# Performance work log

Hardware: AMD Instinct MI355X
Metric: run time of the kernel (lower is better)

The kernel has to match this reference:

```python
"""Hybrid decoder trunk: DEPTH layers of a single pre-norm mixer sub-layer with three parallel
causal token mixers (xLSTM mLSTM, FoX forgetting attention, multi-scale causal pooling), merged by
per-channel sigmoid gates (Griffin-style), followed by one output projection and a residual add.
A final RMSNorm closes the trunk.

Input  x: (BATCH, SEQ, D_MODEL) float32
Output  : (BATCH, SEQ, D_MODEL)
"""
import jax, jax.numpy as jnp
from jax import lax
import numpy as np

D_MODEL = 1024
BATCH = 2
SEQ = 8192
DEPTH = 2

ML_HEADS = 4
ML_WIDTH = D_MODEL
ML_HEAD_DIM = ML_WIDTH // ML_HEADS
ML_CHUNK = 64
CONV_WIDTH = 4
FOX_HEADS = 8
FOX_WIDTH = D_MODEL
FOX_HEAD_DIM = FOX_WIDTH // FOX_HEADS
Q_BLOCK = 128
POOL_GROUPS = 4
POOL_WIDTH = D_MODEL
POOL_GROUP_DIM = POOL_WIDTH // POOL_GROUPS
POOL_WINDOWS = (2, 4, 8, 16)
N_BRANCH = 3
EPS = 1e-6

SPLIT_SIZES = ((ML_WIDTH,) * 5 + (ML_HEADS,) * 2 + (FOX_WIDTH,) * 4 + (FOX_HEADS,)
               + (POOL_WIDTH,) * 2 + (N_BRANCH * D_MODEL,))
N_IN = sum(SPLIT_SIZES)
SPLIT_POINTS = tuple(np.cumsum(SPLIT_SIZES)[:-1].tolist())


def rmsnorm(x, g):
    xf = x.astype(jnp.float32)
    r = lax.rsqrt(jnp.mean(xf * xf, axis=-1, keepdims=True) + EPS)
    return (xf * r).astype(x.dtype) * g


def causal_depthwise_conv(x, w):
    K = w.shape[0]
    S = x.shape[1]
    xp = jnp.pad(x, ((0, 0), (K - 1, 0), (0, 0)))
    out = xp[:, 0:S] * w[0]
    for kk in range(1, K):
        out = out + xp[:, kk:kk + S] * w[kk]
    return out


def mlstm_chunkwise(q, k, v, i_pre, f_pre):
    """Stabilised mLSTM, chunkwise-parallel. q,k,v: (B,S,H,dh); i_pre,f_pre: (B,S,H).
    Returns h: (B,S,H,dh) float32 (before output gate)."""
    B, S, H, dh = q.shape
    L = ML_CHUNK
    nc = S // L
    q = q.astype(jnp.float32) * (dh ** -0.5)
    k = k.astype(jnp.float32)
    v = v.astype(jnp.float32)
    log_f = jax.nn.log_sigmoid(f_pre.astype(jnp.float32))
    i_g = i_pre.astype(jnp.float32)

    def to_chunks(a):
        a = a.reshape((B, nc, L, H) + a.shape[3:])
        return jnp.moveaxis(a, (1, 3), (0, 2))

    tri = jnp.tril(jnp.ones((L, L), dtype=bool))

    def step(carry, inp):
        C, n, m = carry
        qc, kc, vc, ic, fc = inp
        b = jnp.cumsum(fc, axis=-1)
        D = b[..., :, None] - b[..., None, :] + ic[..., None, :]
        D = jnp.where(tri, D, -jnp.inf)
        inter = b + m[..., None]
        m_t = jnp.maximum(inter, jnp.max(D, axis=-1))
        w_inter = jnp.exp(inter - m_t)
        P = jnp.exp(D - m_t[..., None]) * jnp.einsum('bhtd,bhsd->bhts', qc, kc)
        num = (w_inter[..., None] * jnp.einsum('bhvk,bhtk->bhtv', C, qc)
               + jnp.einsum('bhts,bhsv->bhtv', P, vc))
        den = w_inter * jnp.einsum('bhk,bhtk->bht', n, qc) + jnp.sum(P, axis=-1)
        h = num / jnp.maximum(jnp.abs(den), jnp.exp(-m_t))[..., None]
        bL = b[..., -1]
        dec = bL[..., None] - b + ic
        m_new = jnp.maximum(bL + m, jnp.max(dec, axis=-1))
        w_s = jnp.exp(dec - m_new[..., None])
        w_old = jnp.exp(bL + m - m_new)
        C_new = w_old[..., None, None] * C + jnp.einsum('bhsv,bhsk->bhvk', vc * w_s[..., None], kc)
        n_new = w_old[..., None] * n + jnp.einsum('bhs,bhsk->bhk', w_s, kc)
        return (C_new, n_new, m_new), h

    init = (jnp.zeros((B, H, dh, dh), jnp.float32),
            jnp.zeros((B, H, dh), jnp.float32),
            jnp.zeros((B, H), jnp.float32))
    _, hs = lax.scan(step, init, (to_chunks(q), to_chunks(k), to_chunks(v),
                                  to_chunks(i_g), to_chunks(log_f)))
    hs = jnp.moveaxis(hs, (0, 2), (1, 3))
    return hs.reshape(B, S, H, dh)


def forgetting_attention(q, k, v, f_pre):
    """FoX causal softmax attention with cumulative log-forget bias, swept in 128-query blocks.
    q,k,v: (B,S,H,dh); f_pre: (B,S,H). Returns (B,S,H,dh)."""
    B, S, H, dh = q.shape
    scale = dh ** -0.5
    q = jnp.moveaxis(q, 2, 1)
    k = jnp.moveaxis(k, 2, 1)
    v = jnp.moveaxis(v, 2, 1)
    F = jnp.moveaxis(jnp.cumsum(jax.nn.log_sigmoid(f_pre.astype(jnp.float32)), axis=1), 2, 1)
    k_pos = jnp.arange(S)

    def block(i):
        start = i * Q_BLOCK
        qb = lax.dynamic_slice_in_dim(q, start, Q_BLOCK, axis=2)
        Fb = lax.dynamic_slice_in_dim(F, start, Q_BLOCK, axis=2)
        s = (jnp.einsum('bhqd,bhkd->bhqk', qb, k).astype(jnp.float32) * scale
             + Fb[..., :, None] - F[..., None, :])
        q_pos = start + jnp.arange(Q_BLOCK)
        s = jnp.where(k_pos[None, :] <= q_pos[:, None], s, -jnp.inf)
        p = jax.nn.softmax(s, axis=-1).astype(v.dtype)
        return jnp.einsum('bhqk,bhkd->bhqd', p, v)

    out = lax.map(block, jnp.arange(S // Q_BLOCK))
    out = jnp.moveaxis(out, 0, 2).reshape(B, H, S, dh)
    return jnp.moveaxis(out, 1, 2)


def multiscale_pool(u, pool_w, pool_scale):
    """Causal multi-scale pooling: group g averages a trailing window POOL_WINDOWS[g]
    (cumulative-sum form) minus the token itself, then a per-group linear map and a
    per-channel scale. u: (B,S,POOL_WIDTH)."""
    B, S, W = u.shape
    uf = u.astype(jnp.float32)
    cs = jnp.concatenate([jnp.zeros((B, 1, W), jnp.float32), jnp.cumsum(uf, axis=1)], axis=1)
    cs = cs.reshape(B, S + 1, POOL_GROUPS, POOL_GROUP_DIM)
    ug = uf.reshape(B, S, POOL_GROUPS, POOL_GROUP_DIM)
    t = jnp.arange(S)[:, None]
    win = jnp.array(POOL_WINDOWS, dtype=jnp.int32)[None, :]
    lo = jnp.maximum(t + 1 - win, 0)
    g_idx = jnp.arange(POOL_GROUPS)[None, :]
    win_sum = cs[:, 1:] - cs[:, lo, g_idx]
    cnt = jnp.minimum(t + 1, win).astype(jnp.float32)
    d = win_sum / cnt[None, :, :, None] - ug
    y = jnp.einsum('bsgc,gcd->bsgd', d, pool_w.astype(jnp.float32)).reshape(B, S, W)
    return (y * pool_scale).astype(u.dtype)


def hybrid_layer(x, norm_g, w_in, conv_w, ml_bi, ml_bf, ml_norm_g, fox_bf,
                 pool_w, pool_scale, w_branch, w_out):
    B, S, _ = x.shape
    h = rmsnorm(x, norm_g)
    proj = jnp.einsum('bsd,dn->bsn', h, w_in)
    (aq, ak, av, ao, az, ai, af, bq, bk, bv, bz, bf, cu, cz, gates) = jnp.split(proj, SPLIT_POINTS, axis=-1)

    qk = jax.nn.silu(causal_depthwise_conv(jnp.concatenate([aq, ak], axis=-1), conv_w))
    aq, ak = jnp.split(qk, 2, axis=-1)
    hA = mlstm_chunkwise(aq.reshape(B, S, ML_HEADS, ML_HEAD_DIM),
                         ak.reshape(B, S, ML_HEADS, ML_HEAD_DIM),
                         av.reshape(B, S, ML_HEADS, ML_HEAD_DIM),
                         ai + ml_bi, af + ml_bf)
    hA = hA * lax.rsqrt(jnp.mean(hA * hA, axis=-1, keepdims=True) + EPS)
    yA = (hA.reshape(B, S, ML_WIDTH).astype(x.dtype) * ml_norm_g
          * jax.nn.sigmoid(ao) * jax.nn.silu(az))

    hB = forgetting_attention(bq.reshape(B, S, FOX_HEADS, FOX_HEAD_DIM),
                              bk.reshape(B, S, FOX_HEADS, FOX_HEAD_DIM),
                              bv.reshape(B, S, FOX_HEADS, FOX_HEAD_DIM),
                              bf + fox_bf)
    yB = hB.reshape(B, S, FOX_WIDTH) * jax.nn.silu(bz)

    yC = multiscale_pool(cu, pool_w, pool_scale) * jax.nn.silu(cz)

    ys = jnp.stack([yA, yB, yC], axis=2)
    yb = jnp.einsum('bsnw,nwd->bsnd', ys, w_branch)
    g = jax.nn.sigmoid(gates.reshape(B, S, N_BRANCH, D_MODEL))
    merged = jnp.sum(g * yb, axis=2)
    return x + jnp.einsum('bsd,de->bse', merged, w_out)


def setup_inputs(seed: int = 0) -> dict:
    key = jax.random.key(seed)
    ks = jax.random.split(key, 16)
    f32 = jnp.float32
    nrm = lambda k, shape: jax.random.normal(k, shape, f32)
    x = nrm(ks[0], (BATCH, SEQ, D_MODEL))
    norm_g = 1.0 + 0.02 * nrm(ks[1], (DEPTH, D_MODEL))
    w_in = nrm(ks[2], (DEPTH, D_MODEL, N_IN)) * D_MODEL ** -0.5
    conv_w = nrm(ks[3], (DEPTH, CONV_WIDTH, 2 * ML_WIDTH)) * CONV_WIDTH ** -0.5
    ml_bi = 0.1 * nrm(ks[4], (DEPTH, ML_HEADS))
    ml_bf = jnp.linspace(3.0, 6.0, ML_HEADS, dtype=f32)[None, :] + 0.1 * nrm(ks[5], (DEPTH, ML_HEADS))
    ml_norm_g = 1.0 + 0.02 * nrm(ks[6], (DEPTH, ML_WIDTH))
    fox_bf = jnp.linspace(0.0, 4.0, FOX_HEADS, dtype=f32)[None, :] + 0.1 * nrm(ks[7], (DEPTH, FOX_HEADS))
    pool_w = nrm(ks[8], (DEPTH, POOL_GROUPS, POOL_GROUP_DIM, POOL_GROUP_DIM)) * POOL_GROUP_DIM ** -0.5
    pool_scale = 1.0 + 0.02 * nrm(ks[9], (DEPTH, POOL_WIDTH))
    w_branch = nrm(ks[10], (DEPTH, N_BRANCH, ML_WIDTH, D_MODEL)) * ML_WIDTH ** -0.5
    w_out = nrm(ks[11], (DEPTH, D_MODEL, D_MODEL)) * D_MODEL ** -0.5
    final_g = 1.0 + 0.02 * nrm(ks[12], (D_MODEL,))
    return {"x": x, "norm_g": norm_g, "w_in": w_in, "conv_w": conv_w, "ml_bi": ml_bi,
            "ml_bf": ml_bf, "ml_norm_g": ml_norm_g, "fox_bf": fox_bf, "pool_w": pool_w,
            "pool_scale": pool_scale, "w_branch": w_branch, "w_out": w_out, "final_g": final_g}


def reference(x, norm_g, w_in, conv_w, ml_bi, ml_bf, ml_norm_g, fox_bf,
              pool_w, pool_scale, w_branch, w_out, final_g):
    for l in range(DEPTH):
        x = hybrid_layer(x, norm_g[l], w_in[l], conv_w[l], ml_bi[l], ml_bf[l], ml_norm_g[l],
                         fox_bf[l], pool_w[l], pool_scale[l], w_branch[l], w_out[l])
    return rmsnorm(x, final_g)
```

## Files before the change

kernel.hip:

```cpp
#include <hip/hip_runtime.h>
#include <hip/hip_cooperative_groups.h>
#include <cstdio>
#include <cstdint>
namespace cg = cooperative_groups;

#ifndef MK_MULTI
#define MK_MULTI 0
#endif

namespace pg8 {
#define PG8_LAS __attribute__((address_space(3)))
typedef unsigned short bf16_t;
typedef short bf16x8 __attribute__((ext_vector_type(8)));
typedef float f32x4 __attribute__((ext_vector_type(4)));
typedef unsigned u32x4 __attribute__((ext_vector_type(4)));
constexpr int BM = 256, BK = 64, HALF = 128, HTB = HALF * BK * 2  , STAGE_BYTES = 8 * HTB, NXCD = 8, WGM = 8;

__host__ __device__ __forceinline__ int lds_byte(int r, int c) { const int st = (r >> 4) * 2 + (c >> 5), rr = r & 15, cc = c & 31, ob = rr * 64 + cc * 2; return st * 1024 + (ob ^ (((ob >> 9) & 1) << 5)); }
__host__ __device__ __forceinline__ void stage_rc(int b, int& R, int& C) { const int st = b / 1024, sb = b % 1024, swz = sb ^ (((sb >> 9) & 1) << 5); R = (st >> 1) * 16 + swz / 64; C = (st & 1) * 32 + (swz % 64) / 2; }
__host__ __device__ __forceinline__ int perm32(int rho) { const int n = rho >> 4, i = rho & 15; return 8 * (i >> 2) + 4 * n + (i & 3); }

struct Unit { int pm, pn, z; };
struct Gemm { const bf16_t* A; const bf16_t* Bt; int lda, ldb, K; };

// ... 131 lines not shown
#define LAS __attribute__((address_space(3)))

constexpr int M = 16384, S = 8192, D = 1024, NIN = 14352;
constexpr size_t PLANE = (size_t)M * D * 2;
constexpr float EPS = 1e-6f, LOG2E = 1.4426950408889634f;
constexpr size_t MiB = 1048576;
constexpr size_t OFF_WT1 = 12 * PLANE, OFF_WT1B = OFF_WT1 + 18 * MiB, OFF_WT2 = OFF_WT1B + 10 * MiB, OFF_WT3 = OFF_WT2 + 6 * MiB,
    OFF_HALO = OFF_WT3 + 2 * MiB, OFF_GATES = OFF_HALO + 3 * MiB, OFF_A2 = OFF_GATES + MiB, OFF_M2 = OFF_A2 + 262144, OFF_EM = OFF_M2 + 262144,
    OFF_WK = OFF_EM + 262144, OFF_F2 = OFF_WK + 262144, OFF_MP2 = OFF_F2 + 524288, OFF_NST = OFF_MP2 + 4096, OFF_KN2 = OFF_NST + 65536, OFF_QCTR = OFF_KN2 + 256, OFF_END = OFF_QCTR + 256;
constexpr size_t OFF_CST = OFF_WT1;
constexpr int LDS_BYTES = 143360;
constexpr int NPH = 21;
#ifndef ATTNMASK
#define ATTNMASK 3
#endif
#ifndef PHMASK
#define PHMASK 0x7ff
#endif

struct Args { const float* in[13]; float* out; unsigned char* ws; int ph_lo, ph_hi; };

__device__ __forceinline__ float bf2f(unsigned b) { return __uint_as_float(b << 16); }
__device__ __forceinline__ float bflo(unsigned w) { return __uint_as_float(w << 16); }
__device__ __forceinline__ float bfhi(unsigned w) { return __uint_as_float(w & 0xffff0000u); }
__device__ __forceinline__ unsigned pk2(float lo, float hi) { return pg8::cvt_pk_bf16(lo, hi); }
__device__ __forceinline__ float wave_sum(float v) {
#pragma unroll
    for (int o = 32; o; o >>= 1) v += __shfl_xor(v, o);
    return v; }
__device__ __forceinline__ float sigm(float x) { return 1.f / (1.f + __expf(-x)); }
__device__ __forceinline__ float silu(float x) { return x / (1.f + __expf(-x)); }
__device__ __forceinline__ float logsig(float x) { return fminf(x, 0.f) - log1pf(expf(-fabsf(x))); }
__device__ __forceinline__ int crow(int r, int hi) { return (r & 3) + 8 * (r >> 2) + 4 * hi; }

struct SchedStd {
// ... 148 lines not shown
#pragma unroll
      for (int j = 0; j < 8; ++j) v[j] = scr[(kc * 8 + j) * 65 + n];
      u32x4 w; w.x = pk2(v[0], v[1]); w.y = pk2(v[2], v[3]); w.z = pk2(v[4], v[5]); w.w = pk2(v[6], v[7]);
      *(u32x4*)(dst + (size_t)n * 1024 + kc * 8) = w; }
    __syncthreads();
}

__device__ __forceinline__ void phase_prep(const Args& a, int l, LAS unsigned char* lds, int tid) {
    unsigned char* ws = a.ws;
    const float* w_in = a.in[2] + (size_t)l * D * NIN;
    const float* w_br = a.in[10] + (size_t)l * 3 * D * D;
    const float* w_out = a.in[11] + (size_t)l * D * D;
    const float* pool_w = a.in[8] + (size_t)l * 4 * 256 * 256;
    const float* pool_s = a.in[9] + (size_t)l * D;
    LAS float* scr = (LAS float*)lds;
    for (int it = blockIdx.x; it < 17 * 256; it += gridDim.x) {
        const int id = it >> 8, nt = (it & 255) >> 4, kt = it & 15;
        const float* src; int pitch; bf16_t* dst;
        if (id < 9)       { src = w_in + (size_t)(kt * 64) * NIN + g1_srccol(id) + nt * 64; pitch = NIN; dst = (bf16_t*)(ws + OFF_WT1) + (size_t)(id * 1024 + nt * 64) * 1024 + kt * 64; }
        else if (id < 13) { const int q = id - 9; const int prow = (q == 0) ? 0 : q + 1; const int col = (q == 0) ? 10256 : 11280 + (q - 1) * 1024;
                            src = w_in + (size_t)(kt * 64) * NIN + col + nt * 64; pitch = NIN; dst = (bf16_t*)(ws + OFF_WT1B) + (size_t)(prow * 1024 + nt * 64) * 1024 + kt * 64; }
        else if (id < 16) { const int n = id - 13; src = w_br + (size_t)n * D * D + (size_t)(kt * 64) * D + nt * 64; pitch = D; dst = (bf16_t*)(ws + OFF_WT2) + (size_t)(n * 1024 + nt * 64) * 1024 + kt * 64; }
        else              { src = w_out + (size_t)(kt * 64) * D + nt * 64; pitch = D; dst = (bf16_t*)(ws + OFF_WT3) + (size_t)(nt * 64) * 1024 + kt * 64; }
        transpose_tile(src, pitch, dst, scr, tid);
    }
    for (int it = blockIdx.x; it < 256; it += gridDim.x) {
        const int g = it >> 6, kt = (it & 63) >> 2, dt = it & 3;
        LAS float* As = scr; LAS float* Bs = scr + 64 * 65;
        float acc[8];
#pragma unroll
        for (int j = 0; j < 8; ++j) acc[j] = 0.f;
        for (int cc = 0; cc < 4; ++cc) {
#pragma unroll
            for (int i = 0; i < 2; ++i) { const int r = (tid >> 4) + 32 * i, c4 = tid & 15;
                const f32x4 va = *(const f32x4*)(w_in + (size_t)(kt * 64 + r) * NIN + 9232 + g * 256 + cc * 64 + c4 * 4);
                As[r * 65 + c4 * 4 + 0] = va[0]; As[r * 65 + c4 * 4 + 1] = va[1]; As[r * 65 + c4 * 4 + 2] = va[2]; As[r * 65 + c4 * 4 + 3] = va[3];
                const f32x4 vb = *(const f32x4*)(pool_w + (size_t)(g * 256 + cc * 64 + r) * 256 + dt * 64 + c4 * 4);
                Bs[r * 64 + c4 * 4 + 0] = vb[0]; Bs[r * 64 + c4 * 4 + 1] = vb[1]; Bs[r * 64 + c4 * 4 + 2] = vb[2]; Bs[r * 64 + c4 * 4 + 3] = vb[3]; }
            __syncthreads();
// ... 10 lines not shown
    }
    if (blockIdx.x == 0 && tid < 16) { ((unsigned*)(ws + OFF_KN2))[tid] = 0u; ((unsigned*)(ws + OFF_QCTR))[tid] = 0u; }
    LAS float* gw = (LAS float*)lds;
    __syncthreads();
    for (int e = tid; e < 16 * 1024; e += 512) { const int c = e & 15, k = e >> 4; const int col = (c < 8) ? 5120 + c : 9224 + (c - 8); gw[c * 1024 + k] = w_in[(size_t)k * NIN + col]; }
    __syncthreads();
    {
        const float* xin = (l == 0) ? a.in[0] : a.out;
        const float* ng = a.in[1] + (size_t)l * D;
        bf16_t* hb = (bf16_t*)(ws + 10 * PLANE);
        float* gates = (float*)(ws + OFF_GATES);
        const int wid = tid >> 6, lane = tid & 63;
        f32x4 gg[4];
#pragma unroll
        for (int j = 0; j < 4; ++j) gg[j] = *(const f32x4*)(ng + j * 256 + lane * 4);
        for (int row = blockIdx.x * 8 + wid; row < M; row += gridDim.x * 8) {
            f32x4 xv[4]; float ss = 0.f;
#pragma unroll
            for (int j = 0; j < 4; ++j) { xv[j] = *(const f32x4*)(xin + (size_t)row * D + j * 256 + lane * 4); ss += xv[j][0] * xv[j][0] + xv[j][1] * xv[j][1] + xv[j][2] * xv[j][2] + xv[j][3] * xv[j][3]; }
            ss = wave_sum(ss);
            const float r = rsqrtf(ss * (1.f / 1024.f) + EPS);
#pragma unroll
            for (int j = 0; j < 4; ++j) { xv[j] = (xv[j] * r) * gg[j]; u32x2 w; w.x = pk2(xv[j][0], xv[j][1]); w.y = pk2(xv[j][2], xv[j][3]); *(u32x2*)(hb + (size_t)row * D + j * 256 + lane * 4) = w; }
            float ga[16];
#pragma unroll
            for (int c = 0; c < 16; ++c) { float s = 0.f;
#pragma unroll
                for (int j = 0; j < 4; ++j) { const f32x4 wv = *(const LAS f32x4*)(gw + c * 1024 + j * 256 + lane * 4); s += xv[j][0] * wv[0] + xv[j][1] * wv[1] + xv[j][2] * wv[2] + xv[j][3] * wv[3]; }
                ga[c] = wave_sum(s); }
            float outv = ga[0];
#pragma unroll
            for (int c = 1; c < 16; ++c) outv = (lane == c) ? ga[c] : outv;
            if (lane < 16) gates[(size_t)row * 16 + lane] = outv;
        }
    }
    __syncthreads();
}

__device__ __forceinline__ float block_excl_scan_add(float tot, LAS float* sm, int tid) {
    const int lane = tid & 63, wid = tid >> 6; float x = tot;
#pragma unroll
    for (int o = 1; o < 64; o <<= 1) { const float v = __shfl_up(x, o); if (lane >= o) x += v; }
    __syncthreads();
    if (lane == 63) sm[wid] = x;
    __syncthreads();
    float base = 0.f;
    for (int w = 0; w < wid; ++w) base += sm[w];
    return base + x - tot;
// ... 50 lines not shown
        const float pre = block_excl_scan_add(run, sm, tid);
        float* F2 = (float*)(ws + OFF_F2) + (size_t)bh * S + tid * 16;
#pragma unroll 2
        for (int i = 0; i < 16; ++i) F2[i] = (Fs[tid * 16 + i] + pre) * LOG2E;
        __syncthreads();
    }
}

__device__ __forceinline__ void phase_conv(const Args& a, int l, LAS unsigned char* lds, int tid) {
    unsigned char* ws = a.ws;
    const float* cw = a.in[3] + (size_t)l * 4 * 2048;
    const bf16_t* halo = (const bf16_t*)(ws + OFF_HALO);
    const float* WK = (const float*)(ws + OFF_WK);
    LAS float* raw = (LAS float*)lds;
    LAS float* tb = raw + 67 * 65 + 3;
    for (int it = blockIdx.x; it < 256 * 32; it += gridDim.x) {
        const int tt = it >> 5, cs = it & 31;
        const bool isk = cs >= 16;
        bf16_t* pl = (bf16_t*)(ws + (size_t)(isk ? 4 : 3) * PLANE);
        const int c0 = (cs & 15) * 64;
        const int r = tid >> 3, c8 = (tid & 7) * 8;
        { const u32x4 v = *(const u32x4*)(pl + (size_t)(tt * 64 + r) * 1024 + c0 + c8); LAS float* d = raw + (r + 3) * 65 + c8;
          d[0] = bflo(v.x); d[1] = bfhi(v.x); d[2] = bflo(v.y); d[3] = bfhi(v.y); d[4] = bflo(v.z); d[5] = bfhi(v.z); d[6] = bflo(v.w); d[7] = bfhi(v.w); }
        if (tid < 24) { const int hr = tid >> 3; LAS float* d = raw + hr * 65 + c8;
            if ((tt & 127) == 0) { for (int j = 0; j < 8; ++j) d[j] = 0.f; }
            else { const u32x4 v = *(const u32x4*)(halo + ((size_t)(tt - 1) * 3 + hr) * 2048 + cs * 64 + c8);
                d[0] = bflo(v.x); d[1] = bfhi(v.x); d[2] = bflo(v.y); d[3] = bfhi(v.y); d[4] = bflo(v.z); d[5] = bfhi(v.z); d[6] = bflo(v.w); d[7] = bfhi(v.w); } }
        __syncthreads();
        float o[8];
        { const int gc = cs * 64 + c8;
#pragma unroll
          for (int j = 0; j < 8; ++j) { float s = 0.f;
#pragma unroll
              for (int kk = 0; kk < 4; ++kk) s += cw[kk * 2048 + gc + j] * raw[(r + kk) * 65 + c8 + j];
              o[j] = silu(s); } }
        if (!isk) {
#pragma unroll
            for (int j = 0; j < 8; ++j) o[j] *= 0.0625f;
        }
        { u32x4 w; w.x = pk2(o[0], o[1]); w.y = pk2(o[2], o[3]); w.z = pk2(o[4], o[5]); w.w = pk2(o[6], o[7]);
          *(u32x4*)(pl + (size_t)(tt * 64 + r) * 1024 + c0 + c8) = w; }
        if (isk) {
            const int b = tt >> 7, t0 = (tt & 127) * 64, hh = c0 >> 8;
// ... 5 lines not shown
            float v[8];
#pragma unroll
            for (int j = 0; j < 8; ++j) v[j] = tb[c * 65 + t8 + j];
            u32x4 w; w.x = pk2(v[0], v[1]); w.y = pk2(v[2], v[3]); w.z = pk2(v[4], v[5]); w.w = pk2(v[6], v[7]);
            *(u32x4*)((bf16_t*)(ws + 11 * PLANE) + (size_t)(b * 1024 + c0 + c) * 8192 + t0 + t8) = w;
        }
        __syncthreads();
    }
    {
        LAS unsigned* smx = (LAS unsigned*)lds;
        if (tid < 16) smx[tid] = 0u;
        __syncthreads();
        const int wid = tid >> 6, lane = tid & 63;
        const bf16_t* bk = (const bf16_t*)(ws + 8 * PLANE);
        float m0 = 0.f, m1 = 0.f;
        for (int row = blockIdx.x * 8 + wid; row < M; row += gridDim.x * 8) {
            const u32x4 v0 = *(const u32x4*)(bk + (size_t)row * 1024 + lane * 16), v1 = *(const u32x4*)(bk + (size_t)row * 1024 + lane * 16 + 8);
            float s = bflo(v0.x) * bflo(v0.x) + bfhi(v0.x) * bfhi(v0.x) + bflo(v0.y) * bflo(v0.y) + bfhi(v0.y) * bfhi(v0.y) + bflo(v0.z) * bflo(v0.z) + bfhi(v0.z) * bfhi(v0.z) + bflo(v0.w) * bflo(v0.w) + bfhi(v0.w) * bfhi(v0.w)
                    + bflo(v1.x) * bflo(v1.x) + bfhi(v1.x) * bfhi(v1.x) + bflo(v1.y) * bflo(v1.y) + bfhi(v1.y) * bfhi(v1.y) + bflo(v1.z) * bflo(v1.z) + bfhi(v1.z) * bfhi(v1.z) + bflo(v1.w) * bflo(v1.w) + bfhi(v1.w) * bfhi(v1.w);
            s += __shfl_xor(s, 1); s += __shfl_xor(s, 2); s += __shfl_xor(s, 4);
            if (row < S) m0 = fmaxf(m0, s); else m1 = fmaxf(m1, s);
        }
        if ((lane & 7) == 0) { __hip_atomic_fetch_max((unsigned*)(smx + (lane >> 3)), __float_as_uint(m0), __ATOMIC_RELAXED, __HIP_MEMORY_SCOPE_WORKGROUP); __hip_atomic_fetch_max((unsigned*)(smx + 8 + (lane >> 3)), __float_as_uint(m1), __ATOMIC_RELAXED, __HIP_MEMORY_SCOPE_WORKGROUP); }
        __syncthreads();
        if (tid < 16) __hip_atomic_fetch_max((unsigned*)(ws + OFF_KN2) + tid, smx[tid], __ATOMIC_RELAXED, __HIP_MEMORY_SCOPE_AGENT);
        __syncthreads();
    }
}

__device__ __forceinline__ void phase_statescan(const Args& a, int tid) {
    unsigned char* ws = a.ws;
    const float* MP = (const float*)(ws + OFF_MP2);
    bf16_t* Cst = (bf16_t*)(ws + OFF_CST);
    for (int grp = blockIdx.x * 512 + tid; grp < 8 * 16384; grp += gridDim.x * 512) {
        const int bh = grp >> 14, e = (grp & 16383) * 4;
        float C0 = 0.f, C1 = 0.f, C2 = 0.f, C3 = 0.f;
        for (int c = 0; c < 16; ++c) {
            u32x2* p = (u32x2*)(Cst + ((size_t)(bh * 16 + c) * 65536 + e));
            const u32x2 d = *p; u32x2 w; w.x = pk2(C0, C1); w.y = pk2(C2, C3); *p = w;
            const float dec = exp2f(MP[bh * 32 + c] - MP[bh * 32 + c + 1]);
            C0 = dec * C0 + bflo(d.x); C1 = dec * C1 + bfhi(d.x); C2 = dec * C2 + bflo(d.y); C3 = dec * C3 + bfhi(d.y);
        }
    }
    const int wid = tid >> 6, lane = tid & 63;
    bf16_t* nst = (bf16_t*)(ws + OFF_NST);
    for (int gwv = blockIdx.x * 8 + wid; gwv < 2048; gwv += gridDim.x * 8) {
        const int bh = gwv >> 8, k = gwv & 255;
        const bf16_t* row = (const bf16_t*)(ws + 11 * PLANE) + (size_t)((bh >> 2) * 1024 + (bh & 3) * 256 + k) * 8192;
        float n = 0.f;
        for (int c = 0; c < 16; ++c) {
            const u32x4 v = *(const u32x4*)(row + c * 512 + lane * 8);
            float s = bflo(v.x) + bfhi(v.x) + bflo(v.y) + bfhi(v.y) + bflo(v.z) + bfhi(v.z) + bflo(v.w) + bfhi(v.w);
            s = wave_sum(s);
            if (lane == 0) nst[(size_t)(bh * 16 + c) * 256 + k] = (bf16_t)(pk2(n, n) & 0xffff);
            const float dec = exp2f(MP[bh * 32 + c] - MP[bh * 32 + c + 1]);
            n = dec * n + s;
        }
    }
}

#define MFMA32(a, b, c) __builtin_amdgcn_mfma_f32_32x32x16_bf16(a, b, c, 0, 0, 0)
template <int MODE>
__device__ __forceinline__ void attn_unit(const Args& a, int l, int b, int h, int qb, LAS unsigned char* lds, int tid) {
    constexpr int DH = MODE ? 256 : 128, KS = DH / 16, QROWS = MODE ? 128 : 256, VROWS = DH, KP = DH * 2 + 16, VP = 136;
    constexpr int KCH = 64 * DH / 8 / 512, VCH = VROWS * 8 / 512;
    unsigned char* ws = a.ws;
    const int wid = __builtin_amdgcn_readfirstlane(tid >> 6), lane = tid & 63, l32 = lane & 31, hi = lane >> 5;
    const int rg = MODE ? (wid & 3) : wid, vh = MODE ? (wid >> 2) : 0;
    const int q0 = qb * QROWS + rg * 32, tq = q0 + l32;
    const bf16_t* Qp = (const bf16_t*)(ws + (size_t)(MODE ? 3 : 7) * PLANE);
    const bf16_t* Kp = (const bf16_t*)(ws + (size_t)(MODE ? 4 : 8) * PLANE);
    const bf16_t* VTp = (const bf16_t*)(ws + (size_t)(MODE ? 5 : 9) * PLANE);
    const int bh = MODE ? (b * 4 + h) : (b * 8 + h);
    const float* biasG = MODE ? ((const float*)(ws + OFF_A2) + (size_t)bh * S) : ((const float*)(ws + OFF_F2) + (size_t)bh * S);
    LAS unsigned char* Ks = lds; LAS unsigned char* Vs = lds + 64 * KP; LAS float* biasK = (LAS float*)(lds + 64 * KP + VROWS * VP); LAS float* red = biasK + 64;

    bf16x8 qf[MODE ? 1 : KS];
    LAS unsigned char* Qs = lds + 64 * KP + VROWS * VP + 256 + 1024;
// ... 164 lines not shown
        }
    }
    const size_t rowoff = (size_t)(b * S + tq) * 1024;
    if (!MODE) {
        const float lt = l_run + __shfl_xor(l_run, 32);
        const float inv = 1.f / lt;
        bf16_t* bz = (bf16_t*)(ws + 1 * PLANE) + rowoff + h * 128;
#pragma unroll
        for (int vb = 0; vb < 4; ++vb)
#pragma unroll
            for (int i4 = 0; i4 < 4; ++i4) {
                bf16_t* p = bz + vb * 32 + 8 * i4 + 4 * hi;
                const u32x2 z = *(const u32x2*)p;
                u32x2 w; w.x = pk2(O[vb][i4 * 4 + 0] * inv * silu(bflo(z.x)), O[vb][i4 * 4 + 1] * inv * silu(bfhi(z.x)));
                w.y = pk2(O[vb][i4 * 4 + 2] * inv * silu(bflo(z.y)), O[vb][i4 * 4 + 3] * inv * silu(bfhi(z.y)));
                *(u32x2*)p = w;
            }
    } else {
        const float den = l_run + __shfl_xor(l_run, 32) + den_inter;
        const float em = ((const float*)(ws + OFF_EM))[(size_t)bh * S + tq];
        const float invd = 1.f / fmaxf(fabsf(den), em);
        float ssq = 0.f;
#pragma unroll
        for (int vb = 0; vb < 4; ++vb)
#pragma unroll
            for (int i = 0; i < 16; ++i) { O[vb][i] *= invd; ssq += O[vb][i] * O[vb][i]; }
        ssq += __shfl_xor(ssq, 32);
        if (hi == 0) red[(vh * 4 + rg) * 32 + l32] = ssq;
        __syncthreads();
        const float tot = red[rg * 32 + l32] + red[(4 + rg) * 32 + l32];
        const float rs = rsqrtf(tot * (1.f / 256.f) + EPS);
        const float* ng = a.in[6] + (size_t)l * D + h * 256 + vh * 128;
        bf16_t* az = (bf16_t*)(ws) + rowoff + h * 256 + vh * 128;
        const bf16_t* ao = (const bf16_t*)(ws + 6 * PLANE) + rowoff + h * 256 + vh * 128;
#pragma unroll
        for (int vb = 0; vb < 4; ++vb)
#pragma unroll
            for (int i4 = 0; i4 < 4; ++i4) {
                const int v = vb * 32 + 8 * i4 + 4 * hi;
                const u32x2 z = *(const u32x2*)(az + v), o = *(const u32x2*)(ao + v);
                const f32x4 g = *(const f32x4*)(ng + v);
                u32x2 w;
                w.x = pk2(O[vb][i4 * 4 + 0] * rs * g[0] * sigm(bflo(o.x)) * silu(bflo(z.x)), O[vb][i4 * 4 + 1] * rs * g[1] * sigm(bfhi(o.x)) * silu(bfhi(z.x)));
                w.y = pk2(O[vb][i4 * 4 + 2] * rs * g[2] * sigm(bflo(o.y)) * silu(bflo(z.y)), O[vb][i4 * 4 + 3] * rs * g[3] * sigm(bfhi(o.y)) * silu(bfhi(z.y)));
                *(u32x2*)(az + v) = w;
            }
    }
}

__device__ __forceinline__ void phase_attn(const Args& a, int l, LAS unsigned char* lds, int tid) {
    LAS int* slot = (LAS int*)(lds + LDS_BYTES - 16);
    unsigned* ctr = (unsigned*)(a.ws + OFF_QCTR);
    if (ATTNMASK & 1) {
        for (;;) {
            __syncthreads();
            if (tid == 0) *slot = (int)__hip_atomic_fetch_add(ctr, 1u, __ATOMIC_RELAXED, __HIP_MEMORY_SCOPE_AGENT);
            __syncthreads();
            const int idx = *slot;
            if (idx >= 512) break;
            const int h = 7 - (idx >> 6), r = idx & 63;
            attn_unit<0>(a, l, r & 1, h, 31 - (r >> 1), lds, tid);
        }
    }
    __syncthreads();
    if (ATTNMASK & 2) {
        int t2 = tid; asm volatile("" : "+v"(t2));
        for (;;) {
            __syncthreads();
            if (t2 == 0) *slot = (int)__hip_atomic_fetch_add(ctr + 1, 1u, __ATOMIC_RELAXED, __HIP_MEMORY_SCOPE_AGENT);
            __syncthreads();
            const int idx = *slot;
            if (idx >= 512) break;
            const int qm = 3 - (idx >> 7), r = idx & 127, bh = r & 7, ch = r >> 3;
            attn_unit<1>(a, l, bh >> 2, bh & 3, ch * 4 + qm, lds, t2);
        }
    }
    __syncthreads();
}

__device__ __forceinline__ void phase_pool(const Args& a, int tid) {
    unsigned char* ws = a.ws;
    const bf16_t* cu = (const bf16_t*)(ws + 3 * PLANE); bf16_t* cz = (bf16_t*)(ws + 2 * PLANE);
    for (int idx = blockIdx.x * 512 + tid; idx < M * 128; idx += gridDim.x * 512) {
        const int r = idx >> 7, c = (idx & 127) * 8, g = c >> 8, W = 2 << g, t = r & 8191, cnt = (t + 1 < W) ? t + 1 : W;
        float s[8], cur[8];
#pragma unroll
        for (int j = 0; j < 8; ++j) s[j] = 0.f;
        for (int k = 0; k < cnt; ++k) {
            const u32x4 v = *(const u32x4*)(cu + (size_t)(r - k) * 1024 + c);
            const float f[8] = {bflo(v.x), bfhi(v.x), bflo(v.y), bfhi(v.y), bflo(v.z), bfhi(v.z), bflo(v.w), bfhi(v.w)};
#pragma unroll
            for (int j = 0; j < 8; ++j) { s[j] += f[j]; if (k == 0) cur[j] = f[j]; }
        }
        const float ic = 1.f / (float)cnt;
        const u32x4 z = *(const u32x4*)(cz + (size_t)r * 1024 + c);
        const float zf[8] = {bflo(z.x), bfhi(z.x), bflo(z.y), bfhi(z.y), bflo(z.z), bfhi(z.z), bflo(z.w), bfhi(z.w)};
        float o[8];
#pragma unroll
        for (int j = 0; j < 8; ++j) o[j] = (s[j] * ic - cur[j]) * silu(zf[j]);
        u32x4 w; w.x = pk2(o[0], o[1]); w.y = pk2(o[2], o[3]); w.z = pk2(o[4], o[5]); w.w = pk2(o[6], o[7]);
        *(u32x4*)(cz + (size_t)r * 1024 + c) = w;
    }
}

// ... 26 lines not shown
        else if (k == 1 && (PHMASK >> 1 & 1)) {
            phase_scans(a, l, lds, tid);
            pg8::Gemm g{(const bf16_t*)(ws + 10 * PLANE), (const bf16_t*)(ws + OFF_WT1), 1024, 1024, 1024};
            SchedStd Sd; Sd.init(64, 36, G, cb, 1024, 1024);
            EpiG1 E{ws};
            pg8::gemm_phase<EpiG1, SchedStd, true, true>(lds, g, Sd, E, tid);
        }
        else if (k == 2 && (PHMASK >> 2 & 1)) phase_conv(a, l, lds, tid);
        else if (k == 3 && (PHMASK >> 3 & 1)) {
            pg8::Gemm g{(const bf16_t*)(ws + 5 * PLANE), (const bf16_t*)(ws + 11 * PLANE), 8192, 8192, 512};
            SchedA1 Sd{G, cb};
            EpiPlain E{(bf16_t*)(ws + OFF_CST), 256, (size_t)65536, 0};
            pg8::gemm_phase<EpiPlain, SchedA1, true, true>(lds, g, Sd, E, tid);
        }
        else if (k == 4 && (PHMASK >> 4 & 1)) phase_statescan(a, tid);
        else if (k == 5 && (PHMASK >> 5 & 1)) phase_attn(a, l, lds, tid);
        else if (k == 6 && (PHMASK >> 6 & 1)) {
            pg8::Gemm g{(const bf16_t*)(ws + 10 * PLANE), (const bf16_t*)(ws + OFF_WT1B), 1024, 1024, 1024};
            SchedStd Sd; Sd.init(64, 20, G, cb, 1024, 1024);
            EpiPlain E{(bf16_t*)(ws + 2 * PLANE), 1024, (size_t)0, 1};
            pg8::gemm_phase<EpiPlain, SchedStd, true, true>(lds, g, Sd, E, tid);
        }
        else if (k == 7 && (PHMASK >> 7 & 1)) phase_pool(a, tid);
        else if (k == 8 && (PHMASK >> 8 & 1)) {
            pg8::Gemm g{(const bf16_t*)(ws), (const bf16_t*)(ws + OFF_WT2), 1024, 1024, 1024};
            SchedG2 Sd{G, cb};
            EpiG2 E{(const bf16_t*)(ws + 4 * PLANE), (float*)(ws + 7 * PLANE), (bf16_t*)(ws + 9 * PLANE)};
            pg8::gemm_phase<EpiG2, SchedG2, true, true>(lds, g, Sd, E, tid);
        }
        else if (k == 9 && (PHMASK >> 9 & 1)) {
            pg8::Gemm g{(const bf16_t*)(ws + 9 * PLANE), (const bf16_t*)(ws + OFF_WT3), 1024, 1024, 1024};
// ... 10 lines not shown
    static int grid_blocks = 0;
    if (!grid_blocks) {
        hipFuncSetAttribute((const void*)mega, hipFuncAttributeMaxDynamicSharedMemorySize, LDS_BYTES);
        int dev = 0, cus = 0, per_cu = 0;
        hipGetDevice(&dev);
        hipDeviceGetAttribute(&cus, hipDeviceAttributeMultiprocessorCount, dev);
        hipOccupancyMaxActiveBlocksPerMultiprocessor(&per_cu, mega, 512, LDS_BYTES);
        if (per_cu < 1) per_cu = 1;
        grid_blocks = cus * per_cu; if (grid_blocks > 256) grid_blocks = 256;
    }
    if (ws_size < OFF_END) { fprintf(stderr, "workspace too small: %zu < %zu\n", ws_size, (size_t)OFF_END); return; }
    Args a{};
    for (int i = 0; i < 13; ++i) a.in[i] = (const float*)d_in[i];
    a.out = (float*)d_out; a.ws = (unsigned char*)d_ws;
#if MK_MULTI
    for (int ph = 0; ph < NPH; ++ph) { a.ph_lo = ph; a.ph_hi = ph + 1; hipLaunchKernelGGL(mega, dim3(grid_blocks), dim3(512), LDS_BYTES, stream, a); }
#else
    a.ph_lo = 0; a.ph_hi = NPH;
    void* args[] = {&a};
    hipError_t e = hipLaunchCooperativeKernel((void*)mega, dim3(grid_blocks), dim3(512), args, LDS_BYTES, stream);
    if (e != hipSuccess) fprintf(stderr, "cooperative launch failed: %s (grid %d)\n", hipGetErrorString(e), grid_blocks);
#endif
}
```

Before: 3.216 ms.

## Batch global loads ahead of compute across prep, conv, statescan and pool phases

Several memory-bound phases now issue their global loads before consuming them. The weight transpose handles four tiles per barrier, the norm/gate loop processes two rows at once, the conv loop prefetches the next tile, and the key-norm, state-scan and pool loops hoist all their loads into registers. The gate reduction replaces sixteen full wave reductions with a single butterfly transpose-reduce. A disabled-by-default PROBE_RPT timing hook is also added, which runs the attention phase once as a dry pass. The trade-off is more registers and more LDS scratch per block, which could lower occupancy.

```diff
diff --git a/kernel.hip b/kernel.hip
--- a/kernel.hip
+++ b/kernel.hip
@@ -169,11 +169,14 @@
 #ifndef ATTNMASK
 #define ATTNMASK 3
 #endif
+#ifndef PROBE_RPT
+#define PROBE_RPT 0
+#endif
 #ifndef PHMASK
 #define PHMASK 0x7ff
 #endif
 
-struct Args { const float* in[13]; float* out; unsigned char* ws; int ph_lo, ph_hi; };
+struct Args { const float* in[13]; float* out; unsigned char* ws; int ph_lo, ph_hi, dry, pad; };
 
 __device__ __forceinline__ float bf2f(unsigned b) { return __uint_as_float(b << 16); }
 __device__ __forceinline__ float bflo(unsigned w) { return __uint_as_float(w << 16); }
@@ -352,15 +355,39 @@
     const float* pool_w = a.in[8] + (size_t)l * 4 * 256 * 256;
     const float* pool_s = a.in[9] + (size_t)l * D;
     LAS float* scr = (LAS float*)lds;
-    for (int it = blockIdx.x; it < 17 * 256; it += gridDim.x) {
-        const int id = it >> 8, nt = (it & 255) >> 4, kt = it & 15;
-        const float* src; int pitch; bf16_t* dst;
-        if (id < 9)       { src = w_in + (size_t)(kt * 64) * NIN + g1_srccol(id) + nt * 64; pitch = NIN; dst = (bf16_t*)(ws + OFF_WT1) + (size_t)(id * 1024 + nt * 64) * 1024 + kt * 64; }
-        else if (id < 13) { const int q = id - 9; const int prow = (q == 0) ? 0 : q + 1; const int col = (q == 0) ? 10256 : 11280 + (q - 1) * 1024;
-                            src = w_in + (size_t)(kt * 64) * NIN + col + nt * 64; pitch = NIN; dst = (bf16_t*)(ws + OFF_WT1B) + (size_t)(prow * 1024 + nt * 64) * 1024 + kt * 64; }
-        else if (id < 16) { const int n = id - 13; src = w_br + (size_t)n * D * D + (size_t)(kt * 64) * D + nt * 64; pitch = D; dst = (bf16_t*)(ws + OFF_WT2) + (size_t)(n * 1024 + nt * 64) * 1024 + kt * 64; }
-        else              { src = w_out + (size_t)(kt * 64) * D + nt * 64; pitch = D; dst = (bf16_t*)(ws + OFF_WT3) + (size_t)(nt * 64) * 1024 + kt * 64; }
-        transpose_tile(src, pitch, dst, scr, tid);
+    for (int base = blockIdx.x * 4; base < 17 * 256; base += gridDim.x * 4) {
+        f32x4 tv[4][2];
+#pragma unroll
+        for (int q = 0; q < 4; ++q) {
+            const int it = base + q, id = it >> 8, nt = (it & 255) >> 4, kt = it & 15;
+            const float* src; int pitch;
+            if (id < 9)       { src = w_in + (size_t)(kt * 64) * NIN + g1_srccol(id) + nt * 64; pitch = NIN; }
+            else if (id < 13) { const int qq = id - 9; const int col = (qq == 0) ? 10256 : 11280 + (qq - 1) * 1024; src = w_in + (size_t)(kt * 64) * NIN + col + nt * 64; pitch = NIN; }
+            else if (id < 16) { const int n = id - 13; src = w_br + (size_t)n * D * D + (size_t)(kt * 64) * D + nt * 64; pitch = D; }
+            else              { src = w_out + (size_t)(kt * 64) * D + nt * 64; pitch = D; }
+#pragma unroll
+            for (int i = 0; i < 2; ++i) { const int r = (tid >> 4) + 32 * i, c4 = tid & 15; tv[q][i] = *(const f32x4*)(src + (size_t)r * pitch + c4 * 4); }
+        }
+#pragma unroll
+        for (int q = 0; q < 4; ++q)
+#pragma unroll
+            for (int i = 0; i < 2; ++i) { const int r = (tid >> 4) + 32 * i, c4 = tid & 15; LAS float* d = scr + q * 4160 + r * 65 + c4 * 4; d[0] = tv[q][i][0]; d[1] = tv[q][i][1]; d[2] = tv[q][i][2]; d[3] = tv[q][i][3]; }
+        __syncthreads();
+#pragma unroll
+        for (int q = 0; q < 4; ++q) {
+            const int it = base + q, id = it >> 8, nt = (it & 255) >> 4, kt = it & 15;
+            bf16_t* dst;
+            if (id < 9)       dst = (bf16_t*)(ws + OFF_WT1) + (size_t)(id * 1024 + nt * 64) * 1024 + kt * 64;
+            else if (id < 13) { const int qq = id - 9; const int prow = (qq == 0) ? 0 : qq + 1; dst = (bf16_t*)(ws + OFF_WT1B) + (size_t)(prow * 1024 + nt * 64) * 1024 + kt * 64; }
+            else if (id < 16) { const int n = id - 13; dst = (bf16_t*)(ws + OFF_WT2) + (size_t)(n * 1024 + nt * 64) * 1024 + kt * 64; }
+            else              dst = (bf16_t*)(ws + OFF_WT3) + (size_t)(nt * 64) * 1024 + kt * 64;
+            const int n = tid >> 3, kc = tid & 7; float v[8];
+#pragma unroll
+            for (int j = 0; j < 8; ++j) v[j] = scr[q * 4160 + (kc * 8 + j) * 65 + n];
+            u32x4 w; w.x = pk2(v[0], v[1]); w.y = pk2(v[2], v[3]); w.z = pk2(v[4], v[5]); w.w = pk2(v[6], v[7]);
+            *(u32x4*)(dst + (size_t)n * 1024 + kc * 8) = w;
+        }
+        __syncthreads();
     }
     for (int it = blockIdx.x; it < 256; it += gridDim.x) {
         const int g = it >> 6, kt = (it & 63) >> 2, dt = it & 3;
@@ -401,24 +428,39 @@
         f32x4 gg[4];
 #pragma unroll
         for (int j = 0; j < 4; ++j) gg[j] = *(const f32x4*)(ng + j * 256 + lane * 4);
-        for (int row = blockIdx.x * 8 + wid; row < M; row += gridDim.x * 8) {
-            f32x4 xv[4]; float ss = 0.f;
-#pragma unroll
-            for (int j = 0; j < 4; ++j) { xv[j] = *(const f32x4*)(xin + (size_t)row * D + j * 256 + lane * 4); ss += xv[j][0] * xv[j][0] + xv[j][1] * xv[j][1] + xv[j][2] * xv[j][2] + xv[j][3] * xv[j][3]; }
-            ss = wave_sum(ss);
-            const float r = rsqrtf(ss * (1.f / 1024.f) + EPS);
-#pragma unroll
-            for (int j = 0; j < 4; ++j) { xv[j] = (xv[j] * r) * gg[j]; u32x2 w; w.x = pk2(xv[j][0], xv[j][1]); w.y = pk2(xv[j][2], xv[j][3]); *(u32x2*)(hb + (size_t)row * D + j * 256 + lane * 4) = w; }
-            float ga[16];
-#pragma unroll
-            for (int c = 0; c < 16; ++c) { float s = 0.f;
-#pragma unroll
-                for (int j = 0; j < 4; ++j) { const f32x4 wv = *(const LAS f32x4*)(gw + c * 1024 + j * 256 + lane * 4); s += xv[j][0] * wv[0] + xv[j][1] * wv[1] + xv[j][2] * wv[2] + xv[j][3] * wv[3]; }
-                ga[c] = wave_sum(s); }
-            float outv = ga[0];
-#pragma unroll
-            for (int c = 1; c < 16; ++c) outv = (lane == c) ? ga[c] : outv;
-            if (lane < 16) gates[(size_t)row * 16 + lane] = outv;
+        for (int row0 = blockIdx.x * 8 + wid; row0 < M; row0 += gridDim.x * 16) {
+            const int row1 = row0 + gridDim.x * 8;
+            f32x4 xa[2][4];
+#pragma unroll
+            for (int j = 0; j < 4; ++j) { xa[0][j] = *(const f32x4*)(xin + (size_t)row0 * D + j * 256 + lane * 4); xa[1][j] = (row1 < M) ? *(const f32x4*)(xin + (size_t)row1 * D + j * 256 + lane * 4) : (f32x4){0.f, 0.f, 0.f, 0.f}; }
+#pragma unroll
+            for (int rr = 0; rr < 2; ++rr) {
+                const int row = rr ? row1 : row0;
+                if (row >= M) continue;
+                f32x4 xv[4]; float ss = 0.f;
+#pragma unroll
+                for (int j = 0; j < 4; ++j) { xv[j] = xa[rr][j]; ss += xv[j][0] * xv[j][0] + xv[j][1] * xv[j][1] + xv[j][2] * xv[j][2] + xv[j][3] * xv[j][3]; }
+                ss = wave_sum(ss);
+                const float r = rsqrtf(ss * (1.f / 1024.f) + EPS);
+#pragma unroll
+                for (int j = 0; j < 4; ++j) { xv[j] = (xv[j] * r) * gg[j]; u32x2 w; w.x = pk2(xv[j][0], xv[j][1]); w.y = pk2(xv[j][2], xv[j][3]); *(u32x2*)(hb + (size_t)row * D + j * 256 + lane * 4) = w; }
+                float ga[16];
+#pragma unroll
+                for (int c = 0; c < 16; ++c) { float s = 0.f;
+#pragma unroll
+                    for (int j = 0; j < 4; ++j) { const f32x4 wv = *(const LAS f32x4*)(gw + c * 1024 + j * 256 + lane * 4); s += xv[j][0] * wv[0] + xv[j][1] * wv[1] + xv[j][2] * wv[2] + xv[j][3] * wv[3]; }
+                    ga[c] = s; }
+                float b8[8], b4[4], b2[2], b1;
+#pragma unroll
+                for (int i = 0; i < 8; ++i) { const bool hi_ = (lane & 32) != 0; const float send = hi_ ? ga[i] : ga[i + 8], keep = hi_ ? ga[i + 8] : ga[i]; b8[i] = keep + __shfl_xor(send, 32); }
+#pragma unroll
+                for (int i = 0; i < 4; ++i) { const bool hi_ = (lane & 16) != 0; const float send = hi_ ? b8[i] : b8[i + 4], keep = hi_ ? b8[i + 4] : b8[i]; b4[i] = keep + __shfl_xor(send, 16); }
+#pragma unroll
+                for (int i = 0; i < 2; ++i) { const bool hi_ = (lane & 8) != 0; const float send = hi_ ? b4[i] : b4[i + 2], keep = hi_ ? b4[i + 2] : b4[i]; b2[i] = keep + __shfl_xor(send, 8); }
+                { const bool hi_ = (lane & 4) != 0; const float send = hi_ ? b2[0] : b2[1], keep = hi_ ? b2[1] : b2[0]; b1 = keep + __shfl_xor(send, 4); }
+                b1 += __shfl_xor(b1, 2); b1 += __shfl_xor(b1, 1);
+                if ((lane & 3) == 0) gates[(size_t)row * 16 + ((lane >> 2) & 15)] = b1;
+            }
         }
     }
     __syncthreads();
@@ -499,19 +541,27 @@
     const float* WK = (const float*)(ws + OFF_WK);
     LAS float* raw = (LAS float*)lds;
     LAS float* tb = raw + 67 * 65 + 3;
+    const int r = tid >> 3, c8 = (tid & 7) * 8;
+    u32x4 pv = (u32x4){0u, 0u, 0u, 0u}, ph = (u32x4){0u, 0u, 0u, 0u};
+    auto issue = [&](int it) {
+        const int tt = it >> 5, cs = it & 31;
+        const bf16_t* pl = (const bf16_t*)(ws + (size_t)((cs >= 16) ? 4 : 3) * PLANE);
+        pv = *(const u32x4*)(pl + (size_t)(tt * 64 + r) * 1024 + (cs & 15) * 64 + c8);
+        if (tid < 24 && (tt & 127) != 0) ph = *(const u32x4*)(halo + ((size_t)(tt - 1) * 3 + (tid >> 3)) * 2048 + cs * 64 + c8);
+        else ph = (u32x4){0u, 0u, 0u, 0u};
+    };
+    if (blockIdx.x < 256 * 32) issue(blockIdx.x);
     for (int it = blockIdx.x; it < 256 * 32; it += gridDim.x) {
         const int tt = it >> 5, cs = it & 31;
         const bool isk = cs >= 16;
         bf16_t* pl = (bf16_t*)(ws + (size_t)(isk ? 4 : 3) * PLANE);
         const int c0 = (cs & 15) * 64;
-        const int r = tid >> 3, c8 = (tid & 7) * 8;
-        { const u32x4 v = *(const u32x4*)(pl + (size_t)(tt * 64 + r) * 1024 + c0 + c8); LAS float* d = raw + (r + 3) * 65 + c8;
+        { const u32x4 v = pv; LAS float* d = raw + (r + 3) * 65 + c8;
           d[0] = bflo(v.x); d[1] = bfhi(v.x); d[2] = bflo(v.y); d[3] = bfhi(v.y); d[4] = bflo(v.z); d[5] = bfhi(v.z); d[6] = bflo(v.w); d[7] = bfhi(v.w); }
-        if (tid < 24) { const int hr = tid >> 3; LAS float* d = raw + hr * 65 + c8;
-            if ((tt & 127) == 0) { for (int j = 0; j < 8; ++j) d[j] = 0.f; }
-            else { const u32x4 v = *(const u32x4*)(halo + ((size_t)(tt - 1) * 3 + hr) * 2048 + cs * 64 + c8);
-                d[0] = bflo(v.x); d[1] = bfhi(v.x); d[2] = bflo(v.y); d[3] = bfhi(v.y); d[4] = bflo(v.z); d[5] = bfhi(v.z); d[6] = bflo(v.w); d[7] = bfhi(v.w); } }
-        __syncthreads();
+        if (tid < 24) { const u32x4 v = ph; LAS float* d = raw + (tid >> 3) * 65 + c8;
+            d[0] = bflo(v.x); d[1] = bfhi(v.x); d[2] = bflo(v.y); d[3] = bfhi(v.y); d[4] = bflo(v.z); d[5] = bfhi(v.z); d[6] = bflo(v.w); d[7] = bfhi(v.w); }
+        __syncthreads();
+        if (it + (int)gridDim.x < 256 * 32) issue(it + gridDim.x);
         float o[8];
         { const int gc = cs * 64 + c8;
 #pragma unroll
@@ -547,12 +597,19 @@
         const int wid = tid >> 6, lane = tid & 63;
         const bf16_t* bk = (const bf16_t*)(ws + 8 * PLANE);
         float m0 = 0.f, m1 = 0.f;
-        for (int row = blockIdx.x * 8 + wid; row < M; row += gridDim.x * 8) {
-            const u32x4 v0 = *(const u32x4*)(bk + (size_t)row * 1024 + lane * 16), v1 = *(const u32x4*)(bk + (size_t)row * 1024 + lane * 16 + 8);
+        for (int rowb_ = blockIdx.x * 8 + wid; rowb_ < M; rowb_ += gridDim.x * 32) {
+          u32x4 kv[4][2];
+#pragma unroll
+          for (int u = 0; u < 4; ++u) { const int row = rowb_ + u * gridDim.x * 8; if (row < M) { kv[u][0] = *(const u32x4*)(bk + (size_t)row * 1024 + lane * 16); kv[u][1] = *(const u32x4*)(bk + (size_t)row * 1024 + lane * 16 + 8); } else { kv[u][0] = (u32x4){0u,0u,0u,0u}; kv[u][1] = (u32x4){0u,0u,0u,0u}; } }
+#pragma unroll
+          for (int u = 0; u < 4; ++u) {
+            const int row = rowb_ + u * gridDim.x * 8; if (row >= M) continue;
+            const u32x4 v0 = kv[u][0], v1 = kv[u][1];
             float s = bflo(v0.x) * bflo(v0.x) + bfhi(v0.x) * bfhi(v0.x) + bflo(v0.y) * bflo(v0.y) + bfhi(v0.y) * bfhi(v0.y) + bflo(v0.z) * bflo(v0.z) + bfhi(v0.z) * bfhi(v0.z) + bflo(v0.w) * bflo(v0.w) + bfhi(v0.w) * bfhi(v0.w)
                     + bflo(v1.x) * bflo(v1.x) + bfhi(v1.x) * bfhi(v1.x) + bflo(v1.y) * bflo(v1.y) + bfhi(v1.y) * bfhi(v1.y) + bflo(v1.z) * bflo(v1.z) + bfhi(v1.z) * bfhi(v1.z) + bflo(v1.w) * bflo(v1.w) + bfhi(v1.w) * bfhi(v1.w);
             s += __shfl_xor(s, 1); s += __shfl_xor(s, 2); s += __shfl_xor(s, 4);
             if (row < S) m0 = fmaxf(m0, s); else m1 = fmaxf(m1, s);
+          }
         }
         if ((lane & 7) == 0) { __hip_atomic_fetch_max((unsigned*)(smx + (lane >> 3)), __float_as_uint(m0), __ATOMIC_RELAXED, __HIP_MEMORY_SCOPE_WORKGROUP); __hip_atomic_fetch_max((unsigned*)(smx + 8 + (lane >> 3)), __float_as_uint(m1), __ATOMIC_RELAXED, __HIP_MEMORY_SCOPE_WORKGROUP); }
         __syncthreads();
@@ -567,12 +624,15 @@
     bf16_t* Cst = (bf16_t*)(ws + OFF_CST);
     for (int grp = blockIdx.x * 512 + tid; grp < 8 * 16384; grp += gridDim.x * 512) {
         const int bh = grp >> 14, e = (grp & 16383) * 4;
+        u32x2 dv[16];
+#pragma unroll
+        for (int c = 0; c < 16; ++c) dv[c] = *(const u32x2*)(Cst + ((size_t)(bh * 16 + c) * 65536 + e));
         float C0 = 0.f, C1 = 0.f, C2 = 0.f, C3 = 0.f;
+#pragma unroll
         for (int c = 0; c < 16; ++c) {
-            u32x2* p = (u32x2*)(Cst + ((size_t)(bh * 16 + c) * 65536 + e));
-            const u32x2 d = *p; u32x2 w; w.x = pk2(C0, C1); w.y = pk2(C2, C3); *p = w;
+            u32x2 w; w.x = pk2(C0, C1); w.y = pk2(C2, C3); *(u32x2*)(Cst + ((size_t)(bh * 16 + c) * 65536 + e)) = w;
             const float dec = exp2f(MP[bh * 32 + c] - MP[bh * 32 + c + 1]);
-            C0 = dec * C0 + bflo(d.x); C1 = dec * C1 + bfhi(d.x); C2 = dec * C2 + bflo(d.y); C3 = dec * C3 + bfhi(d.y);
+            C0 = dec * C0 + bflo(dv[c].x); C1 = dec * C1 + bfhi(dv[c].x); C2 = dec * C2 + bflo(dv[c].y); C3 = dec * C3 + bfhi(dv[c].y);
         }
     }
     const int wid = tid >> 6, lane = tid & 63;
@@ -581,8 +641,12 @@
         const int bh = gwv >> 8, k = gwv & 255;
         const bf16_t* row = (const bf16_t*)(ws + 11 * PLANE) + (size_t)((bh >> 2) * 1024 + (bh & 3) * 256 + k) * 8192;
         float n = 0.f;
+        u32x4 nv[16];
+#pragma unroll
+        for (int c = 0; c < 16; ++c) nv[c] = *(const u32x4*)(row + c * 512 + lane * 8);
+#pragma unroll
         for (int c = 0; c < 16; ++c) {
-            const u32x4 v = *(const u32x4*)(row + c * 512 + lane * 8);
+            const u32x4 v = nv[c];
             float s = bflo(v.x) + bfhi(v.x) + bflo(v.y) + bfhi(v.y) + bflo(v.z) + bfhi(v.z) + bflo(v.w) + bfhi(v.w);
             s = wave_sum(s);
             if (lane == 0) nst[(size_t)(bh * 16 + c) * 256 + k] = (bf16_t)(pk2(n, n) & 0xffff);
@@ -594,7 +658,7 @@
 
 #define MFMA32(a, b, c) __builtin_amdgcn_mfma_f32_32x32x16_bf16(a, b, c, 0, 0, 0)
 template <int MODE>
-__device__ __forceinline__ void attn_unit(const Args& a, int l, int b, int h, int qb, LAS unsigned char* lds, int tid) {
+__device__ __forceinline__ void attn_unit(const Args& a, int l, int b, int h, int qb, LAS unsigned char* lds, int tid, const bool dry = false) {
     constexpr int DH = MODE ? 256 : 128, KS = DH / 16, QROWS = MODE ? 128 : 256, VROWS = DH, KP = DH * 2 + 16, VP = 136;
     constexpr int KCH = 64 * DH / 8 / 512, VCH = VROWS * 8 / 512;
     unsigned char* ws = a.ws;
@@ -789,7 +853,7 @@
                 const u32x2 z = *(const u32x2*)p;
                 u32x2 w; w.x = pk2(O[vb][i4 * 4 + 0] * inv * silu(bflo(z.x)), O[vb][i4 * 4 + 1] * inv * silu(bfhi(z.x)));
                 w.y = pk2(O[vb][i4 * 4 + 2] * inv * silu(bflo(z.y)), O[vb][i4 * 4 + 3] * inv * silu(bfhi(z.y)));
-                *(u32x2*)p = w;
+                if (!dry) *(u32x2*)p = w;
             }
     } else {
         const float den = l_run + __shfl_xor(l_run, 32) + den_inter;
@@ -818,14 +882,14 @@
                 u32x2 w;
                 w.x = pk2(O[vb][i4 * 4 + 0] * rs * g[0] * sigm(bflo(o.x)) * silu(bflo(z.x)), O[vb][i4 * 4 + 1] * rs * g[1] * sigm(bfhi(o.x)) * silu(bfhi(z.x)));
                 w.y = pk2(O[vb][i4 * 4 + 2] * rs * g[2] * sigm(bflo(o.y)) * silu(bflo(z.y)), O[vb][i4 * 4 + 3] * rs * g[3] * sigm(bfhi(o.y)) * silu(bfhi(z.y)));
-                *(u32x2*)(az + v) = w;
+                if (!dry) *(u32x2*)(az + v) = w;
             }
     }
 }
 
-__device__ __forceinline__ void phase_attn(const Args& a, int l, LAS unsigned char* lds, int tid) {
+__device__ __forceinline__ void phase_attn(const Args& a, int l, LAS unsigned char* lds, int tid, const bool dry = false) {
     LAS int* slot = (LAS int*)(lds + LDS_BYTES - 16);
-    unsigned* ctr = (unsigned*)(a.ws + OFF_QCTR);
+    unsigned* ctr = (unsigned*)(a.ws + OFF_QCTR) + (dry ? 2 : 0);
     if (ATTNMASK & 1) {
         for (;;) {
             __syncthreads();
@@ -834,7 +898,7 @@
             const int idx = *slot;
             if (idx >= 512) break;
             const int h = 7 - (idx >> 6), r = idx & 63;
-            attn_unit<0>(a, l, r & 1, h, 31 - (r >> 1), lds, tid);
+            attn_unit<0>(a, l, r & 1, h, 31 - (r >> 1), lds, tid, dry);
         }
     }
     __syncthreads();
@@ -847,7 +911,7 @@
             const int idx = *slot;
             if (idx >= 512) break;
             const int qm = 3 - (idx >> 7), r = idx & 127, bh = r & 7, ch = r >> 3;
-            attn_unit<1>(a, l, bh >> 2, bh & 3, ch * 4 + qm, lds, t2);
+            attn_unit<1>(a, l, bh >> 2, bh & 3, ch * 4 + qm, lds, t2, dry);
         }
     }
     __syncthreads();
@@ -861,8 +925,12 @@
         float s[8], cur[8];
 #pragma unroll
         for (int j = 0; j < 8; ++j) s[j] = 0.f;
-        for (int k = 0; k < cnt; ++k) {
-            const u32x4 v = *(const u32x4*)(cu + (size_t)(r - k) * 1024 + c);
+        u32x4 wv[16];
+#pragma unroll
+        for (int k = 0; k < 16; ++k) wv[k] = (k < cnt) ? *(const u32x4*)(cu + (size_t)(r - k) * 1024 + c) : (u32x4){0u, 0u, 0u, 0u};
+#pragma unroll
+        for (int k = 0; k < 16; ++k) {
+            const u32x4 v = wv[k];
             const float f[8] = {bflo(v.x), bfhi(v.x), bflo(v.y), bfhi(v.y), bflo(v.z), bfhi(v.z), bflo(v.w), bfhi(v.w)};
 #pragma unroll
             for (int j = 0; j < 8; ++j) { s[j] += f[j]; if (k == 0) cur[j] = f[j]; }
@@ -919,7 +987,7 @@
             pg8::gemm_phase<EpiPlain, SchedA1, true, true>(lds, g, Sd, E, tid);
         }
         else if (k == 4 && (PHMASK >> 4 & 1)) phase_statescan(a, tid);
-        else if (k == 5 && (PHMASK >> 5 & 1)) phase_attn(a, l, lds, tid);
+        else if (k == 5 && (PHMASK >> 5 & 1)) phase_attn(a, l, lds, tid, PROBE_RPT ? (a.dry != 0) : false);
         else if (k == 6 && (PHMASK >> 6 & 1)) {
             pg8::Gemm g{(const bf16_t*)(ws + 10 * PLANE), (const bf16_t*)(ws + OFF_WT1B), 1024, 1024, 1024};
             SchedStd Sd; Sd.init(64, 20, G, cb, 1024, 1024);
@@ -960,7 +1028,12 @@
     for (int i = 0; i < 13; ++i) a.in[i] = (const float*)d_in[i];
     a.out = (float*)d_out; a.ws = (unsigned char*)d_ws;
 #if MK_MULTI
-    for (int ph = 0; ph < NPH; ++ph) { a.ph_lo = ph; a.ph_hi = ph + 1; hipLaunchKernelGGL(mega, dim3(grid_blocks), dim3(512), LDS_BYTES, stream, a); }
+    for (int ph = 0; ph < NPH; ++ph) {
+        const int k = (ph == 20) ? 10 : ph % 10;
+        const int reps = ((PROBE_RPT >> k) & 1) ? 2 : 1;
+        for (int rep = 0; rep < reps; ++rep) { a.ph_lo = ph; a.ph_hi = ph + 1; a.dry = (k == 5 && reps == 2 && rep == 0) ? 1 : 0;
+            hipLaunchKernelGGL(mega, dim3(grid_blocks), dim3(512), LDS_BYTES, stream, a); }
+    }
 #else
     a.ph_lo = 0; a.ph_hi = NPH;
     void* args[] = {&a};
```

Result: faster. 3.058 ms (-4.9%).
